# Kernel tuning notes

Hardware: AMD Instinct MI355X
Metric: run time of the kernel (lower is better)

## Reference

```python
import math
import jax, jax.numpy as jnp
from jax import lax
import numpy as np

D_MODEL = 2048
BATCH = 4
SEQ = 4096
DEPTH = 4
DEC_BATCH = 1
DEC_SEQ = 8192

HEAD_DIM = 64
A_HEADS = 8
A_KV = 2
A_HALF_WIN = 128
B_HEADS = 8
B_PATTERNS = ((128, 1), (512, 4), (2048, 16))
C_HEADS = 4
C_VDIM = 2 * HEAD_DIM
D_HEADS = 8
D_KV = 2
GRID_W = 64
ROPE_THETA = 10000.0
ROPE_PAIRS = HEAD_DIM // 4
QBLK = 128
NUM_BUCKETS = 32
RELPOS_MAX_DIST = 1024
N_BIAS_HEADS = A_HEADS + B_HEADS + C_HEADS
FF_DIM = -(-8 * D_MODEL // (3 * 256)) * 256
N_MOD = 6

SPLIT_SIZES = (
    A_HEADS * HEAD_DIM, A_KV * HEAD_DIM, A_KV * HEAD_DIM,
    B_HEADS * HEAD_DIM, B_HEADS * HEAD_DIM, B_HEADS * HEAD_DIM,
    C_HEADS * 2 * HEAD_DIM, C_HEADS * 2 * HEAD_DIM, C_HEADS * C_VDIM,
    D_HEADS * HEAD_DIM, D_KV * HEAD_DIM, D_KV * HEAD_DIM,
)
IN_WIDTH = sum(SPLIT_SIZES)
MIX_WIDTH = A_HEADS * HEAD_DIM + B_HEADS * HEAD_DIM + C_HEADS * C_VDIM + D_HEADS * HEAD_DIM
NEG_INF = -1e30


def rms_norm(x, g, eps=1e-6):
    xf = x.astype(jnp.float32)
    y = xf * lax.rsqrt(jnp.mean(xf * xf, axis=-1, keepdims=True) + eps)
    return (y * g.astype(jnp.float32)).astype(x.dtype)


def relpos_bucket(rel):
    half = NUM_BUCKETS // 2
    max_exact = half // 2
    n = jnp.abs(rel)
    nf = jnp.maximum(n, 1).astype(jnp.float32)
    large = max_exact + (jnp.log(nf / max_exact) / math.log(RELPOS_MAX_DIST / max_exact)
                         * (half - max_exact)).astype(jnp.int32)
    large = jnp.minimum(large, half - 1)
    return jnp.where(rel > 0, half, 0) + jnp.where(n < max_exact, n, large)


def relpos_bias(table, rel):
    return jnp.moveaxis(table[relpos_bucket(rel)].astype(jnp.float32), -1, 0)


def banded_attention(q, k, v, half_win, stride, bias_tab, sink=None):
    N, L, KV, G, d = q.shape
    blk = half_win
    nb = -(-L // blk)
    pad = nb * blk - L
    qb = jnp.pad(q, ((0, 0), (0, pad), (0, 0), (0, 0), (0, 0))).reshape(N, nb, blk, KV, G, d)

    def windows(t):
        tp = jnp.pad(t, ((0, 0), (blk, blk + pad), (0, 0), (0, 0))).reshape(N, nb + 2, blk, KV, t.shape[-1])
        return jnp.concatenate([tp[:, :-2], tp[:, 1:-1], tp[:, 2:]], axis=2)

    kw, vw = windows(k), windows(v)
    rel = jnp.arange(3 * blk)[None, :] - blk - jnp.arange(blk)[:, None]
    kpos = (jnp.arange(nb) * blk)[:, None, None] + jnp.arange(blk)[None, :, None] + rel[None]
    valid = (jnp.abs(rel) <= half_win)[None] & (kpos >= 0) & (kpos < L)
    bias = relpos_bias(bias_tab, rel * stride).reshape(KV, G, blk, 3 * blk)
    s = jnp.einsum('nbqhgd,nbkhd->nbhgqk', qb, kw, preferred_element_type=jnp.float32) * (d ** -0.5)
    s = jnp.where(valid[None, :, None, None], s + bias, NEG_INF)
    m = jnp.max(s, axis=-1, keepdims=True)
    if sink is not None:
        sk = sink.astype(jnp.float32).reshape(1, 1, KV, G, 1, 1)
        m = jnp.maximum(m, sk)
    p = jnp.exp(s - m)
    denom = jnp.sum(p, axis=-1, keepdims=True)
    if sink is not None:
        denom = denom + jnp.exp(sk - m)
    o = jnp.einsum('nbhgqk,nbkhe->nbqhge', (p / denom).astype(v.dtype), vw)
    lse = jnp.moveaxis((m + jnp.log(denom))[..., 0], -1, 2)
    o = o.reshape(N, nb * blk, KV, G, -1)[:, :L]
    lse = lse.reshape(N, nb * blk, KV, G)[:, :L]
    return o, lse


def to_strided(t, r):
    B, T = t.shape[:2]
    t = t.reshape(B, T // r, r, *t.shape[2:])
    return jnp.swapaxes(t, 1, 2).reshape(B * r, T // r, *t.shape[3:])


def from_strided(t, B):
    N, L = t.shape[:2]
    r = N // B
    t = t.reshape(B, r, L, *t.shape[2:])
    return jnp.swapaxes(t, 1, 2).reshape(B, L * r, *t.shape[3:])


def dilated_mixture(q, k, v, bias_tab):
    B = q.shape[0]
    outs, lses = [], []
    for window, r in B_PATTERNS:
        o, lse = banded_attention(to_strided(q, r)[:, :, :, None], to_strided(k, r), to_strided(v, r),
                                  window // (2 * r), r, bias_tab)
        outs.append(from_strided(o[:, :, :, 0], B))
        lses.append(from_strided(lse[..., 0], B))
    w = jax.nn.softmax(jnp.stack(lses), axis=0)
    out = jnp.einsum('pbth,pbthd->bthd', w, jnp.stack(outs).astype(jnp.float32))
    return out.astype(q.dtype)


def diff_attention(q, k, v, lam, bias_tab, subln_g, lam_init):
    B, T, H, _, d = q.shape
    nb = T // QBLK
    qb = jnp.moveaxis(q.reshape(B, nb, QBLK, H, 2, d), 1, 0)
    kpos = jnp.arange(T)

    def block(args):
        qblk, i = args
        rel = kpos[None, :] - (i * QBLK + jnp.arange(QBLK))[:, None]
        bias = relpos_bias(bias_tab, rel)
        s = jnp.einsum('bqhmd,bkhmd->bhmqk', qblk, k, preferred_element_type=jnp.float32) * (d ** -0.5)
        p = jax.nn.softmax(s + bias[None, :, None], axis=-1)
        a = p[:, :, 0] - lam * p[:, :, 1]
        return jnp.einsum('bhqk,bkhe->bqhe', a.astype(v.dtype), v)

    o = lax.map(block, (qb, jnp.arange(nb)))
    o = jnp.moveaxis(o, 0, 1).reshape(B, T, H, -1)
    return rms_norm(o, subln_g) * (1.0 - lam_init)


def dense_gqa(q, k, v):
    B, T, KV, G, d = q.shape
    nb = T // QBLK
    qb = jnp.moveaxis(q.reshape(B, nb, QBLK, KV, G, d), 1, 0)

    def block(qblk):
        s = jnp.einsum('bqhgd,bkhd->bhgqk', qblk, k, preferred_element_type=jnp.float32) * (d ** -0.5)
        p = jax.nn.softmax(s, axis=-1)
        return jnp.einsum('bhgqk,bkhd->bqhgd', p.astype(v.dtype), v)

    o = lax.map(block, qb)
    return jnp.moveaxis(o, 0, 1).reshape(B, T, KV * G * d)


def axial_rope_tables(T):
    rows = T // GRID_W
    r_idx, c_idx = jnp.meshgrid(jnp.arange(rows), jnp.arange(GRID_W), indexing='ij')
    pos = jnp.stack([r_idx.reshape(-1), c_idx.reshape(-1)], axis=-1).astype(jnp.float32)
    inv_freq = ROPE_THETA ** (-jnp.arange(ROPE_PAIRS, dtype=jnp.float32) / ROPE_PAIRS)
    ang = pos[:, :, None] * inv_freq
    return jnp.cos(ang), jnp.sin(ang)


def apply_axial_rope(x, cos, sin):
    xf = x.astype(jnp.float32).reshape(*x.shape[:-1], 2, 2, ROPE_PAIRS)
    x1, x2 = xf[..., 0, :], xf[..., 1, :]
    c, s = cos[:, None], sin[:, None]
    out = jnp.stack([x1 * c - x2 * s, x2 * c + x1 * s], axis=-2)
    return out.reshape(x.shape).astype(x.dtype)


def encoder_trunk(x, c, w_mod, b_mod, norm_mix, norm_ffn, w_in, w_out, qk_gain, sink_a,
                  relpos_table, diff_lambda, diff_subln, w_gate_up, w_down):
    B, T, _ = x.shape
    cos, sin = axial_rope_tables(T)
    tab_a = relpos_table[:, :A_HEADS]
    tab_b = relpos_table[:, A_HEADS:A_HEADS + B_HEADS]
    tab_c = relpos_table[:, A_HEADS + B_HEADS:]
    split_at = [int(i) for i in np.cumsum(SPLIT_SIZES)[:-1]]
    for l in range(DEPTH):
        mod = (jax.nn.silu(c) @ w_mod[l] + b_mod[l]).reshape(B, N_MOD, D_MODEL)[:, :, None, :]
        shift_m, scale_m, gate_m, shift_f, scale_f, gate_f = [mod[:, j] for j in range(N_MOD)]
        h = rms_norm(x, norm_mix[l]) * (1 + scale_m) + shift_m
        (qa, ka, va, qb, kb, vb, qc, kc, vc, qd, kd, vd) = jnp.split(h @ w_in[l], split_at, axis=-1)

        qa = rms_norm(qa.reshape(B, T, A_HEADS, HEAD_DIM), qk_gain[l, 0, 0]).reshape(
            B, T, A_KV, A_HEADS // A_KV, HEAD_DIM)
        ka = rms_norm(ka.reshape(B, T, A_KV, HEAD_DIM), qk_gain[l, 0, 1])
        out_a, _ = banded_attention(qa, ka, va.reshape(B, T, A_KV, HEAD_DIM), A_HALF_WIN, 1, tab_a,
                                    sink_a[l].reshape(A_KV, A_HEADS // A_KV))
        out_a = out_a.reshape(B, T, A_HEADS * HEAD_DIM)

        qb = rms_norm(qb.reshape(B, T, B_HEADS, HEAD_DIM), qk_gain[l, 1, 0])
        kb = rms_norm(kb.reshape(B, T, B_HEADS, HEAD_DIM), qk_gain[l, 1, 1])
        out_b = dilated_mixture(qb, kb, vb.reshape(B, T, B_HEADS, HEAD_DIM), tab_b).reshape(
            B, T, B_HEADS * HEAD_DIM)

        lam_init = 0.8 - 0.6 * math.exp(-0.3 * l)
        lv = diff_lambda[l].astype(jnp.float32)
        lam = jnp.exp(jnp.sum(lv[0] * lv[1])) - jnp.exp(jnp.sum(lv[2] * lv[3])) + lam_init
        qc = rms_norm(qc.reshape(B, T, C_HEADS, 2, HEAD_DIM), qk_gain[l, 2, 0])
        kc = rms_norm(kc.reshape(B, T, C_HEADS, 2, HEAD_DIM), qk_gain[l, 2, 1])
        out_c = diff_attention(qc, kc, vc.reshape(B, T, C_HEADS, C_VDIM), lam, tab_c, diff_subln[l],
                               lam_init).reshape(B, T, C_HEADS * C_VDIM)

        qd = apply_axial_rope(rms_norm(qd.reshape(B, T, D_HEADS, HEAD_DIM), qk_gain[l, 3, 0]), cos, sin)
        kd = apply_axial_rope(rms_norm(kd.reshape(B, T, D_KV, HEAD_DIM), qk_gain[l, 3, 1]), cos, sin)
        out_d = dense_gqa(qd.reshape(B, T, D_KV, D_HEADS // D_KV, HEAD_DIM), kd,
                          vd.reshape(B, T, D_KV, HEAD_DIM))

        mix = jnp.concatenate([out_a, out_b, out_c, out_d], axis=-1) @ w_out[l]
        x = x + gate_m * mix

        h = rms_norm(x, norm_ffn[l]) * (1 + scale_f) + shift_f
        g, u = jnp.split(h @ w_gate_up[l], 2, axis=-1)
        x = x + gate_f * ((jax.nn.silu(g) * u) @ w_down[l])
    return x


def setup_inputs(seed: int = 0) -> dict:
    key = jax.random.key(seed)
    ks = jax.random.split(key, 18)

    def nrm(k, shape, s):
        return jax.random.normal(k, shape, jnp.float32) * s

    b_mod = nrm(ks[5], (DEPTH, N_MOD, D_MODEL), 0.02)
    b_mod = b_mod.at[:, 2].add(1.0).at[:, 5].add(1.0).reshape(DEPTH, N_MOD * D_MODEL)
    return {
        "x_prompt": nrm(ks[0], (BATCH, SEQ, D_MODEL), 1.0),
        "x_sample": nrm(ks[1], (DEC_BATCH, DEC_SEQ, D_MODEL), 1.0),
        "c_prompt": nrm(ks[2], (BATCH, D_MODEL), 1.0),
        "c_sample": nrm(ks[3], (DEC_BATCH, D_MODEL), 1.0),
        "w_mod": nrm(ks[4], (DEPTH, D_MODEL, N_MOD * D_MODEL), 0.2 * D_MODEL ** -0.5),
        "b_mod": b_mod,
        "norm_mix": 1.0 + nrm(ks[6], (DEPTH, D_MODEL), 0.02),
        "norm_ffn": 1.0 + nrm(ks[7], (DEPTH, D_MODEL), 0.02),
        "w_in": nrm(ks[8], (DEPTH, D_MODEL, IN_WIDTH), D_MODEL ** -0.5),
        "w_out": nrm(ks[9], (DEPTH, MIX_WIDTH, D_MODEL), MIX_WIDTH ** -0.5),
        "qk_gain": 1.0 + nrm(ks[10], (DEPTH, 4, 2, HEAD_DIM), 0.02),
        "sink_a": nrm(ks[11], (DEPTH, A_HEADS), 0.5),
        "relpos_table": nrm(ks[12], (NUM_BUCKETS, N_BIAS_HEADS), 0.5),
        "diff_lambda": nrm(ks[13], (DEPTH, 4, HEAD_DIM), 0.1),
        "diff_subln": 1.0 + nrm(ks[14], (DEPTH, C_VDIM), 0.02),
        "w_gate_up": nrm(ks[15], (DEPTH, D_MODEL, 2 * FF_DIM), D_MODEL ** -0.5),
        "w_down": nrm(ks[16], (DEPTH, FF_DIM, D_MODEL), FF_DIM ** -0.5),
    }


def reference(x_prompt, x_sample, c_prompt, c_sample, w_mod, b_mod, norm_mix, norm_ffn, w_in, w_out,
              qk_gain, sink_a, relpos_table, diff_lambda, diff_subln, w_gate_up, w_down):
    weights = (w_mod, b_mod, norm_mix, norm_ffn, w_in, w_out, qk_gain, sink_a, relpos_table,
               diff_lambda, diff_subln, w_gate_up, w_down)
    y_prompt = encoder_trunk(x_prompt, c_prompt, *weights)
    y_sample = encoder_trunk(x_sample, c_sample, *weights)
    return (y_prompt, y_sample)
```

## Files before the change

kernel.hip:

```cpp
#include <hip/hip_runtime.h>
#include <cstdio>
#include <cstdint>

#ifndef MK_PER_PHASE
#define MK_PER_PHASE 0
#endif


#ifndef SKIP_PRO
#define SKIP_PRO 0
#endif
#ifndef SKIP_NORM
#define SKIP_NORM 0
#endif
#ifndef SKIP_GIN
#define SKIP_GIN 0
#endif
#ifndef SKIP_ATT
#define SKIP_ATT 0
#endif
#ifndef SKIP_CMB
#define SKIP_CMB 0
#endif
#ifndef SKIP_GOUT
// ... 99 lines not shown
    XcdBarrier b; b.bar = bar; b.x = xb_xcc_id(); b.st = st;
    if (threadIdx.x == 0) (void)xb_add(&bar[XB_XCNT(b.x)], 1u);
    return b;
}
__device__ __forceinline__ void xcd_barrier_complete(unsigned* bar, unsigned x, unsigned& nloc, unsigned& nx) {
    const unsigned G = gridDim.x * gridDim.y * gridDim.z;
    unsigned sum, cnt, mine, sp = 0u;
    for (;;) {
        sum = 0u; cnt = 0u; mine = 0u;
#pragma unroll
        for (unsigned j = 0; j < 16; ++j) { const unsigned c = xb_ld(&bar[XB_XCNT(j)]); sum += c; cnt += (c > 0u) ? 1u : 0u; mine = (j == x) ? c : mine; }
        if (sum == G) break;
        __builtin_amdgcn_s_sleep(1);
        if ((++sp & 255u) == 0u) { if (xb_ld(&bar[XB_TMO])) break; if (sp > XB_SPIN_CAP) { atomicAdd(&bar[XB_TMO], 1u); break; } }
    }
    nloc = mine > 0u ? mine : 1u; nx = cnt > 0u ? cnt : 1u;
}
__device__ __forceinline__ void xcd_barrier(const XcdBarrier& b) {
    asm volatile("s_waitcnt vmcnt(0)" ::: "memory");
    __syncthreads();
    if (threadIdx.x == 0) {
        unsigned* bar = b.bar;
        __builtin_amdgcn_s_waitcnt(0);
        unsigned nloc = b.st[0], nx = b.st[1];
        if (nloc == 0u) { xcd_barrier_complete(bar, b.x, nloc, nx); b.st[0] = nloc; b.st[1] = nx; }
        const unsigned old = xb_add(&bar[XB_XSUB(b.x)], 1u);
        const unsigned gen = old / nloc;
        if (old + 1u == (gen + 1u) * nloc) {
            __builtin_amdgcn_fence(__ATOMIC_RELEASE, "agent");
            asm volatile("s_waitcnt vmcnt(0)" ::: "memory");
            const unsigned og = xb_add(&bar[XB_TOP], 1u);
            const unsigned tg = og / nx;
            if (og + 1u == (tg + 1u) * nx) xb_add(&bar[XB_TOPGEN], 1u);
            else XB_SPIN(xb_ld(&bar[XB_TOPGEN]) == tg, bar);
            __builtin_amdgcn_fence(__ATOMIC_ACQUIRE, "agent");
            xb_add(&bar[XB_XGEN(b.x)], 1u);
            asm volatile("s_waitcnt vmcnt(0)" ::: "memory");
        } else {
            XB_SPIN(xb_ld(&bar[XB_XGEN(b.x)]) == gen, bar);
            __builtin_amdgcn_fence(__ATOMIC_ACQUIRE, "agent");
            asm volatile("s_waitcnt vmcnt(0)" ::: "memory");
        }
    }
    __syncthreads();
}

namespace pg8 {
constexpr int BM = 256, BK = 64, HALF = 128, HTB = HALF * BK * 2, STAGE_BYTES = 8 * HTB, NXCD = 8, WGM = 4;
__host__ __device__ __forceinline__ int lds_byte(int r, int c) { const int st = (r >> 4) * 2 + (c >> 5), rr = r & 15, cc = c & 31, ob = rr * 64 + cc * 2; return st * 1024 + (ob ^ (((ob >> 9) & 1) << 5)); }
__host__ __device__ __forceinline__ void stage_rc(int b, int& R, int& C) { const int st = b / 1024, sb = b % 1024, swz = sb ^ (((sb >> 9) & 1) << 5); R = (st >> 1) * 16 + swz / 64; C = (st & 1) * 32 + (swz % 64) / 2; }
struct Unit { int pm, pn; };
struct Gemm { const bf16* A; const bf16* Bt; int M, N, K; };
struct StaticOrder {
    int nM, nN, nwg, G, c;
    __host__ __device__ void init(int M_, int N_, int G_, int c_) { nM = M_ / BM; nN = N_ / BM; nwg = nM * nN; G = G_; c = c_; }
    __host__ __device__ bool next(int i, Unit& u) const {
        const long L = (long)i * G + c; if (L >= nwg) return false;
        int wgid = (int)L; { const int q = nwg / NXCD, r = nwg % NXCD, xcd = wgid % NXCD, off = wgid / NXCD; wgid = (xcd < r ? xcd * (q + 1) : r * (q + 1) + (xcd - r) * q) + off; }
        const int nig = WGM * nN, gid = wgid / nig, fm = gid * WGM, gsz = (nM - fm) < WGM ? (nM - fm) : WGM;
        u.pm = fm + ((wgid % nig) % gsz); u.pn = (wgid % nig) / gsz; return true;
    }
};
template <class Epi>
__device__ __forceinline__ void gemm_phase(LAS unsigned char* lds, const Gemm g, const StaticOrder& S, const Epi& E) {
    int tid = threadIdx.x; asm volatile("" : "+v"(tid));
    const int wid = __builtin_amdgcn_readfirstlane(tid >> 6), lane = tid & 63, wr = wid >> 2, wc = wid & 3, fr = lane & 15, fq = lane >> 4;
    const int K = g.K, nt = K / BK;
    unsigned voffA[2];
#pragma unroll
    for (int i = 0; i < 2; ++i) { int R, C; stage_rc(tid * 16 + i * 8192, R, C); voffA[i] = (unsigned)(R * K + C) * 2u; }
    const size_t kstep = (size_t)(BK * 2);
    const size_t hstep = (size_t)HALF * K * 2;
    const size_t tstep = 2 * hstep;
    const unsigned ldsw = (unsigned)wid * 1024u;
    const int aoff = lds_byte(wr * 64 + fr, fq * 8), boff = lds_byte(wc * 32 + fr, fq * 8);
#define PG8_SA(b, h) (((b) * 2 + (h)) * HTB)
#define PG8_SB(b, h) ((4 + (b) * 2 + (h)) * HTB)
#define PG8_STAGE(bufoff, gbase) do { _Pragma("unroll") for (int _i = 0; _i < 2; ++_i) \
        __builtin_amdgcn_global_load_lds((const unsigned*)((const char*)(gbase) + voffA[_i]), (LAS unsigned*)(lds + (bufoff) + ldsw + _i * 8192), 16, 0, 0); } while (0)
#define PG8_LDA(dst, b, h) do { _Pragma("unroll") for (int m = 0; m < 4; ++m) _Pragma("unroll") for (int k = 0; k < 2; ++k) dst[m][k] = *(const LAS bf16x8*)(lds + PG8_SA(b, h) + aoff + m * 2048 + k * 1024); } while (0)
#define PG8_LDB(dst, b, h) do { _Pragma("unroll") for (int n = 0; n < 2; ++n) _Pragma("unroll") for (int k = 0; k < 2; ++k) dst[n][k] = *(const LAS bf16x8*)(lds + PG8_SB(b, h) + boff + n * 2048 + k * 1024); } while (0)
#define PG8_MMA(ai, bj, At, Bt) do { __builtin_amdgcn_s_setprio(1); _Pragma("unroll") for (int m = 0; m < 4; ++m) _Pragma("unroll") for (int n = 0; n < 2; ++n) _Pragma("unroll") for (int k = 0; k < 2; ++k) \
        acc[ai][bj][m][n] = __builtin_amdgcn_mfma_f32_16x16x32_bf16(Bt[n][k], At[m][k], acc[ai][bj][m][n], 0, 0, 0); __builtin_amdgcn_s_setprio(0); } while (0)
#define PG8_WAIT_V(n) asm volatile("s_waitcnt vmcnt(" #n ")" ::: "memory")
#define PG8_WAIT_L(n) asm volatile("s_waitcnt lgkmcnt(" #n ")" ::: "memory")
#define PG8_BAR __builtin_amdgcn_s_barrier()
#define PG8_SCHED __builtin_amdgcn_sched_barrier(0)
    Unit cur, nxt; int ui = 0;
    if (!S.next(0, cur)) return;
    f32x4 acc[2][2][4][2];
#pragma unroll
    for (int a = 0; a < 2; ++a)
#pragma unroll
        for (int b = 0; b < 2; ++b)
#pragma unroll
            for (int m = 0; m < 4; ++m)
#pragma unroll
                for (int n = 0; n < 2; ++n) acc[a][b][m][n] = (f32x4){0.f, 0.f, 0.f, 0.f};
    bf16x8 At[4][2], B0[2][2], B1[2][2];
    const char* cA = (const char*)g.A + (size_t)cur.pm * tstep; const char* cB = (const char*)g.Bt + (size_t)cur.pn * tstep;
    PG8_STAGE(PG8_SB(0, 0), cB); PG8_STAGE(PG8_SB(0, 1), cB + hstep); PG8_STAGE(PG8_SA(0, 0), cA); PG8_STAGE(PG8_SA(0, 1), cA + hstep);
    if (wr == 1) PG8_BAR;
    PG8_WAIT_V(2); PG8_BAR;
    PG8_STAGE(PG8_SB(1, 0), cB + kstep); PG8_STAGE(PG8_SA(1, 0), cA + kstep); PG8_STAGE(PG8_SB(1, 1), cB + hstep + kstep);
    PG8_WAIT_V(6); PG8_BAR;
    for (;;) {
        const bool has_next = S.next(ui + 1, nxt);
        const char* nA = has_next ? (const char*)g.A + (size_t)nxt.pm * tstep : cA; const char* nB = has_next ? (const char*)g.Bt + (size_t)nxt.pn * tstep : cB;
        for (int t = 0; t < nt; t += 2) {
            const bool last = (t == nt - 2);
            const char* a1 = cA + (size_t)(t + 1) * kstep;
            const char* a2 = last ? nA : cA + (size_t)(t + 2) * kstep; const char* b2 = last ? nB : cB + (size_t)(t + 2) * kstep;
            const char* a3 = a2 + kstep; const char* b3 = b2 + kstep;
            PG8_LDB(B0, 0, 0); PG8_LDB(B1, 0, 1); PG8_SCHED; PG8_LDA(At, 0, 0); PG8_STAGE(PG8_SA(1, 1), a1 + hstep);
            PG8_WAIT_V(8); PG8_WAIT_L(0); PG8_BAR; PG8_MMA(0, 0, At, B0); PG8_MMA(0, 1, At, B1); PG8_BAR; PG8_SCHED;
            PG8_LDA(At, 0, 1); PG8_STAGE(PG8_SB(0, 0), b2); PG8_STAGE(PG8_SB(0, 1), b2 + hstep); PG8_STAGE(PG8_SA(0, 0), a2);
            PG8_WAIT_V(8); PG8_WAIT_L(0); PG8_BAR; PG8_MMA(1, 0, At, B0); PG8_MMA(1, 1, At, B1); PG8_BAR; PG8_SCHED;
            PG8_LDB(B0, 1, 0); PG8_LDB(B1, 1, 1); PG8_SCHED; PG8_LDA(At, 1, 0); PG8_STAGE(PG8_SA(0, 1), a2 + hstep);
            PG8_WAIT_V(8); PG8_WAIT_L(0); PG8_BAR; PG8_MMA(0, 0, At, B0); PG8_MMA(0, 1, At, B1); PG8_BAR; PG8_SCHED;
            PG8_LDA(At, 1, 1); PG8_STAGE(PG8_SB(1, 0), b3); PG8_STAGE(PG8_SB(1, 1), b3 + hstep); PG8_STAGE(PG8_SA(1, 0), a3);
            PG8_WAIT_V(8); PG8_WAIT_L(0); PG8_BAR; PG8_MMA(1, 0, At, B0); PG8_MMA(1, 1, At, B1); PG8_BAR; PG8_SCHED;
        }
        if (wr == 0) PG8_BAR;
        E(acc, cur, wr, wc, fr, fq);
        if (!has_next) break;
#pragma unroll
        for (int a = 0; a < 2; ++a)
#pragma unroll
            for (int b = 0; b < 2; ++b)
#pragma unroll
                for (int m = 0; m < 4; ++m)
#pragma unroll
                    for (int n = 0; n < 2; ++n) acc[a][b][m][n] = (f32x4){0.f, 0.f, 0.f, 0.f};
        cur = nxt; cA = nA; cB = nB; ++ui;
        if (wr == 1) PG8_BAR;
    }
    PG8_WAIT_V(0);
    PG8_BAR;
#undef PG8_SA
#undef PG8_SB
#undef PG8_STAGE
#undef PG8_LDA
#undef PG8_LDB
#undef PG8_MMA
#undef PG8_WAIT_V
#undef PG8_WAIT_L
#undef PG8_BAR
#undef PG8_SCHED
}

struct EpiQKV {
    bf16* O; const float* gains  ; const float2* rope  ;
    __device__ __forceinline__ void operator()(f32x4 (&acc)[2][2][4][2], const Unit& u, int wr, int wc, int fr, int fq) const {
        const int hg = u.pn * 4 + wc;
        int gi = -1; bool isq = false, rp = false;
        if (hg < 8) { gi = 0; isq = true; } else if (hg < 10) gi = 1; else if (hg < 12) gi = -1;
        else if (hg < 20) { gi = 2; isq = true; } else if (hg < 28) gi = 3; else if (hg < 36) gi = -1;
        else if (hg < 44) { gi = 4; isq = true; } else if (hg < 52) gi = 5; else if (hg < 60) gi = -1;
        else if (hg < 68) { gi = 6; isq = true; rp = true; } else if (hg < 70) { gi = 7; rp = true; }
        f32x4 gv[2][2];
#pragma unroll
        for (int bj = 0; bj < 2; ++bj)
#pragma unroll
            for (int n = 0; n < 2; ++n) { gv[bj][n] = (gi >= 0) ? *(const f32x4*)(gains + gi * 64 + 32 * (fq & 1) + 16 * n + 8 * (fq >> 1) + 4 * bj) : (f32x4){1.f, 1.f, 1.f, 1.f}; if (isq) gv[bj][n] = gv[bj][n] * QSCALE; }
#pragma unroll
        for (int ai = 0; ai < 2; ++ai)
#pragma unroll
            for (int m = 0; m < 4; ++m) {
                const int row = u.pm * BM + ai * HALF + wr * 64 + m * 16 + fr;
                f32x4 v[2][2];
#pragma unroll
                for (int bj = 0; bj < 2; ++bj)
#pragma unroll
                    for (int n = 0; n < 2; ++n) v[bj][n] = acc[ai][bj][m][n];
                float rstd = 1.f;
                if (gi >= 0) {
                    float ss = 0.f;
#pragma unroll
                    for (int bj = 0; bj < 2; ++bj)
#pragma unroll
                        for (int n = 0; n < 2; ++n) ss += (v[bj][n][0] * v[bj][n][0] + v[bj][n][1] * v[bj][n][1]) + (v[bj][n][2] * v[bj][n][2] + v[bj][n][3] * v[bj][n][3]);
                    ss += __shfl_xor(ss, 16); ss += __shfl_xor(ss, 32);
                    rstd = __builtin_amdgcn_rsqf(ss * (1.0f / 64.0f) + 1e-6f);
                }
#pragma unroll
                for (int bj = 0; bj < 2; ++bj)
#pragma unroll
                    for (int n = 0; n < 2; ++n) v[bj][n] = v[bj][n] * (gv[bj][n] * rstd);
                if (rp) {
                    const int t = pos_of_row(row);
                    const int pos = (fq & 1) ? (t & 63) : (t >> 6);
#pragma unroll
                    for (int bj = 0; bj < 2; ++bj) {
                        const float2* rp_ = rope + pos * 16 + 8 * (fq >> 1) + 4 * bj;
                        const f32x4 cs0 = *(const f32x4*)rp_, cs1 = *(const f32x4*)(rp_ + 2);
                        const float c[4] = {cs0[0], cs0[2], cs1[0], cs1[2]}, s[4] = {cs0[1], cs0[3], cs1[1], cs1[3]};
#pragma unroll
                        for (int i = 0; i < 4; ++i) { const float x1 = v[bj][0][i], x2 = v[bj][1][i]; v[bj][0][i] = x1 * c[i] - x2 * s[i]; v[bj][1][i] = x2 * c[i] + x1 * s[i]; }
                    }
                }
                bf16* rowp = O + (size_t)row * INW + hg * 64 + 32 * (fq & 1) + 8 * (fq >> 1);
#pragma unroll
                for (int n = 0; n < 2; ++n) { u32x4 w; w.x = cvtpk(v[0][n][0], v[0][n][1]); w.y = cvtpk(v[0][n][2], v[0][n][3]); w.z = cvtpk(v[1][n][0], v[1][n][1]); w.w = cvtpk(v[1][n][2], v[1][n][3]);
                    *(u32x4*)(rowp + 16 * n) = w; }
            }
    }
};
struct EpiResid {
    void* dst; const void* srcp; const void* srcs;
    const float* gate  ; float gsc; int src_f32, dst_f32, pad_;
    __device__ __forceinline__ void operator()(f32x4 (&acc)[2][2][4][2], const Unit& u, int wr, int wc, int fr, int fq) const {
        const int b = seq_of_row(u.pm * BM);
        const int col0 = u.pn * BM + wc * 32 + fq * 8;
        const float* gvec = gate + (size_t)b * (6 * DM) + col0;
        f32x4 gv[2][2];
#pragma unroll
        for (int bj = 0; bj < 2; ++bj)
#pragma unroll
            for (int n = 0; n < 2; ++n) gv[bj][n] = *(const f32x4*)(gvec + bj * HALF + n * 4) * gsc;
#pragma unroll
        for (int am = 0; am < 4; ++am) {
            const int ai = am >> 1;
            f32x4 xv[2][2][2];
#pragma unroll
            for (int mm = 0; mm < 2; ++mm) { const int m = (am & 1) * 2 + mm; const int row = u.pm * BM + ai * HALF + wr * 64 + m * 16 + fr;
                const size_t eo = ((row < MP) ? (size_t)row : (size_t)(row - MP)) * DM + col0;
                if (src_f32) { const float* rp = (const float*)((row < MP) ? srcp : srcs) + eo;
#pragma unroll
                    for (int bj = 0; bj < 2; ++bj)
#pragma unroll
                        for (int n = 0; n < 2; ++n) xv[mm][bj][n] = *(const f32x4*)(rp + bj * HALF + n * 4); }
                else { const bf16* rp = (const bf16*)((row < MP) ? srcp : srcs) + eo;
#pragma unroll
                    for (int bj = 0; bj < 2; ++bj) { const u32x4 w = *(const u32x4*)(rp + bj * HALF);
                        xv[mm][bj][0] = (f32x4){__uint_as_float(w.x << 16), __uint_as_float(w.x & 0xffff0000u), __uint_as_float(w.y << 16), __uint_as_float(w.y & 0xffff0000u)};
                        xv[mm][bj][1] = (f32x4){__uint_as_float(w.z << 16), __uint_as_float(w.z & 0xffff0000u), __uint_as_float(w.w << 16), __uint_as_float(w.w & 0xffff0000u)}; } }
            }
#pragma unroll
            for (int mm = 0; mm < 2; ++mm) { const int m = (am & 1) * 2 + mm; const size_t eo = (size_t)(u.pm * BM + ai * HALF + wr * 64 + m * 16 + fr) * DM + col0;
#pragma unroll
                for (int bj = 0; bj < 2; ++bj) { const f32x4 x0 = xv[mm][bj][0] + gv[bj][0] * acc[ai][bj][m][0], x1 = xv[mm][bj][1] + gv[bj][1] * acc[ai][bj][m][1];
                    if (dst_f32) { *(f32x4*)((float*)dst + eo + bj * HALF) = x0; *(f32x4*)((float*)dst + eo + bj * HALF + 4) = x1; }
                    else { u32x4 w; w.x = cvtpk(x0[0], x0[1]); w.y = cvtpk(x0[2], x0[3]); w.z = cvtpk(x1[0], x1[1]); w.w = cvtpk(x1[2], x1[3]); *(u32x4*)((bf16*)dst + eo + bj * HALF) = w; } }
            }
            asm volatile("" ::: "memory");
        }
    }
};
struct EpiSwiglu {
    bf16* O;
    __device__ __forceinline__ void operator()(f32x4 (&acc)[2][2][4][2], const Unit& u, int wr, int wc, int fr, int fq) const {
#pragma unroll
        for (int ai = 0; ai < 2; ++ai)
#pragma unroll
            for (int m = 0; m < 4; ++m) {
                const int row = u.pm * BM + ai * HALF + wr * 64 + m * 16 + fr;
                float a[2][4];
#pragma unroll
                for (int bj = 0; bj < 2; ++bj)
#pragma unroll
                    for (int i = 0; i < 4; ++i) { const float gg = acc[ai][bj][m][0][i], uu = acc[ai][bj][m][1][i]; a[bj][i] = gg * uu * __builtin_amdgcn_rcpf(1.0f + __builtin_amdgcn_exp2f(-gg * LOG2E)); }
                u32x4 w; w.x = cvtpk(a[0][0], a[0][1]); w.y = cvtpk(a[0][2], a[0][3]); w.z = cvtpk(a[1][0], a[1][1]); w.w = cvtpk(a[1][2], a[1][3]);
                *(u32x4*)(O + (size_t)row * FF + u.pn * 128 + wc * 32 + fq * 8) = w;
            }
    }
};
}

namespace att {
constexpr int A_K = 0, A_V = 24576, A_WSF = 73728, A_LUT = 75776, A_END = 92416;
constexpr int LUTW = 1025, LUTC = 512;
struct AU {
    const bf16* q; const bf16* k; const bf16* v; long rs;
    int q0, kv0, nt;
    int W, hcol, rmul;
    void* o; long ors;
    float* lse; long lrs;
    int sink4, has_sink;
    float mfix; int res;
    int wsh, of32;
};
__device__ __forceinline__ int crow(int r, int hi) { return (r & 3) + 8 * (r >> 2) + 4 * hi; }
__device__ __forceinline__ void glds16(const void* gsrc, unsigned lds_dst) { unsigned keep;
    asm volatile("s_mov_b32 %0, m0\n\ts_mov_b32 m0, %2\n\ts_nop 0\n\tglobal_load_lds_dwordx4 %1, off\n\ts_mov_b32 m0, %0" : "=&s"(keep) : "v"(gsrc), "s"(lds_dst) : "memory"); }
#define LDS_ADDR(p) ((unsigned)__builtin_amdgcn_readfirstlane((int)(unsigned)(size_t)(p)))
__device__ __forceinline__ int t5_bucket(int rel) {
    const int n = rel < 0 ? -rel : rel;
    const int v = n < 8 ? n : 8 + (n >= 15) + (n >= 27) + (n >= 50) + (n >= 91) + (n >= 166) + (n >= 305) + (n >= 559);
    return v + (rel > 0 ? 16 : 0);
}
template <int MODE>
__device__ __forceinline__ void attn_dense(const AU& u, LAS unsigned char* lds, const float* __restrict__ relpos) {
    constexpr int DV = (MODE == 1) ? 128 : 64, NDB = DV / 32, VSLOT = 64 * DV * 2, NVP = DV / 64;
    constexpr int CL = 656;
    constexpr int A_Vx = (MODE == 2) ? 49152 : A_V, A_WSFx = (MODE == 2) ? 98304 : A_WSF, A_LUTx = (MODE == 2) ? 100352 : A_LUT;
    constexpr float THR = 8.0f;
    int tid = threadIdx.x; asm volatile("" : "+v"(tid));
    const int lane = tid & 63, r32 = lane & 31, hi = lane >> 5; const int wid = __builtin_amdgcn_readfirstlane(tid >> 6);
    const bf16* ksrc = u.k + (long)(u.kv0 + lane) * u.rs + wid * 8;
    const bf16* vsrc = u.v + (long)(u.kv0 + 16 * (wid & 3) + (lane >> 2)) * u.rs + (wid >> 2) * 32 + (lane & 3) * 8;
    const long tstride = 64 * u.rs;
#define DN_DMA_K(t, slot) glds16(ksrc + (long)(t) * tstride, LDS_ADDR(lds + A_K + (slot) * 8192 + wid * 1024))
#define DN_DMA_V(t, slot) do { \
      glds16(vsrc + (long)(t) * tstride, LDS_ADDR(lds + A_Vx + (slot) * VSLOT + wid * 1024)); \
      if (DV == 128) glds16(vsrc + (long)(t) * tstride + 64, LDS_ADDR(lds + A_Vx + (slot) * VSLOT + (wid + 8) * 1024)); \
    } while (0)
    const bool res = (MODE == 2) && (u.res != 0);
    if (res) { for (int j = 0; j < u.nt; ++j) { DN_DMA_K(j, j); DN_DMA_V(j, j); } }
    else { DN_DMA_K(0, 0); DN_DMA_V(0, 0); DN_DMA_K(1, 1); DN_DMA_K(2, 2); }
    LAS float* lut = (LAS float*)(lds + A_LUTx);
    LAS float* wsf = (LAS float*)(lds + A_WSFx) + wid * 64;
    const int gh = (MODE == 2) ? (wid >> u.wsh) : 0;
    const int qw = (MODE == 2) ? (u.q0 + 32 * (wid & ((1 << u.wsh) - 1))) : (u.q0 + wid * 32);
    bf16x8 qr[4];
    { const bf16* qp = u.q + (long)(qw + r32) * u.rs + hi * 8 + 64 * gh;
#pragma unroll
      for (int d0 = 0; d0 < 4; ++d0) qr[d0] = *(const bf16x8*)(qp + d0 * 16); }
    float bL = 0.f, bR = 0.f;
    if (MODE == 1) {
        float tv[3];
#pragma unroll
        for (int k = 0; k < 3; ++k) { const int i = tid + 512 * k; tv[k] = (i < 2 * CL + 1) ? relpos[t5_bucket(i - CL) * 20 + u.hcol] : 0.f; }
        bL = relpos[15 * 20 + u.hcol] * LOG2E; bR = relpos[31 * 20 + u.hcol] * LOG2E;
#pragma unroll
        for (int k = 0; k < 3; ++k) { const int i = tid + 512 * k; if (i < 2 * CL + 1) lut[i] = tv[k] * LOG2E; }
    }
    if (MODE == 2) {
        const int ng = 8 >> u.wsh;
        const int nv = 2 * u.W + 1;
        float tv[3]; int ti[3];
#pragma unroll
        for (int k = 0; k < 3; ++k) { const int j = tid + 512 * k; const int gg = j / nv, rel = (j % nv) - u.W; ti[k] = (j < ng * nv) ? gg * LUTW + rel + LUTC : -1;
            tv[k] = (j < ng * nv) ? relpos[t5_bucket(rel * u.rmul) * 20 + u.hcol + gg] : 0.f; }
        for (int i = tid; i < ng * LUTW; i += 512) { const int rel = (i % LUTW) - LUTC; const int ar = rel < 0 ? -rel : rel; if (ar > u.W) lut[i] = NEG_BIG; }
#pragma unroll
        for (int k = 0; k < 3; ++k) if (ti[k] >= 0) lut[ti[k]] = tv[k] * LOG2E;
        lut += gh * LUTW;
    }
    const int tlo_ = (qw - u.W - u.kv0) > 0 ? ((qw - u.W - u.kv0) >> 6) : 0;
    const int ta = res ? (tlo_ < u.nt - u.res ? tlo_ : u.nt - u.res) : 0;
    const int nt = res ? u.res : u.nt;
    const int ntd = res ? 0 : u.nt;
    const int kv0w = u.kv0 + 64 * ta;
#define SBAR() __builtin_amdgcn_sched_barrier(0)
#define PIN(x) asm volatile("" : "+v"(x))
#define EX2(v) __builtin_amdgcn_exp2f(v)
#define MFMA32(a, b, c) __builtin_amdgcn_mfma_f32_32x32x16_bf16(a, b, c, 0, 0, 0)
#define DN_KLOAD2(Ks_, j) do { kf[2 * (j)] = *(const LAS bf16x8*)((Ks_) + (j) * 2048); kf[2 * (j) + 1] = *(const LAS bf16x8*)((Ks_) + (j) * 2048 + 512); } while (0)
#define DN_VFRAG(dst, Vs_, db, ks) do { \
      const s16x4 lo_ = __builtin_bit_cast(s16x4, __builtin_amdgcn_ds_read_tr16_b64_v4i16((LAS s16x4*)((Vs_) + ((db) * 4 + (ks)) * 1024))); \
      const s16x4 hh_ = __builtin_bit_cast(s16x4, __builtin_amdgcn_ds_read_tr16_b64_v4i16((LAS s16x4*)((Vs_) + ((db) * 4 + (ks)) * 1024 + 512))); \
      dst = (bf16x8){lo_[0], lo_[1], lo_[2], lo_[3], hh_[0], hh_[1], hh_[2], hh_[3]}; } while (0)
#define DN_KIND(t_) ((MODE == 1) ? ((kv0w + 64 * (t_) + 63 - qw <= -559) ? 2 : (kv0w + 64 * (t_) - qw - 31 >= 559) ? 3 : 1) : (MODE == 2) ? 1 : 0)
#define DN_BIAS(S0, S1, t_) do { const LAS float* lp_ = lut + (kv0w + 64 * (t_) - (qw + r32) + 4 * hi + ((MODE == 2) ? LUTC : CL)); \
      _Pragma("unroll") for (int r = 0; r < 16; ++r) { S0[r] += lp_[(r & 3) + 8 * (r >> 2)]; S1[r] += lp_[32 + (r & 3) + 8 * (r >> 2)]; } } while (0)
#define MX3(a, b, c) __builtin_fmaxf(__builtin_fmaxf((a), (b)), (c))
#define DN_ROWMAX(rm_, S0, S1) do { float ra_ = MX3(S0[0], S0[1], S1[0]), rb_ = MX3(S0[2], S0[3], S1[1]); ra_ = MX3(ra_, S1[2], S1[3]); \
      _Pragma("unroll") for (int r = 4; r < 16; r += 4) { ra_ = MX3(ra_, S0[r], S0[r + 1]); rb_ = MX3(rb_, S0[r + 2], S0[r + 3]); ra_ = MX3(ra_, S1[r], S1[r + 1]); rb_ = MX3(rb_, S1[r + 2], S1[r + 3]); } \
      rm_ = __builtin_fmaxf(ra_, rb_); rm_ = __builtin_fmaxf(rm_, __shfl_xor(rm_, 32)); } while (0)
#define PKW(P, B) cvtpk(P[B], P[(B) + 1])
    const int koff = hi * 1024 + r32 * 16;
    const int voff = ((lane >> 4) & 1) * 32 + (lane & 3) * 8 + (4 * hi + ((lane & 15) >> 2)) * 64;
    const float mfix = u.mfix;
    float l_run = 0.f, cb_cur = 0.f;
    f32x16 o[NDB];
#pragma unroll
    for (int db = 0; db < NDB; ++db)
#pragma unroll
        for (int r = 0; r < 16; ++r) o[db][r] = 0.f;
    f32x16 negm;
    const f32x16 zero16 = {0.f, 0.f, 0.f, 0.f, 0.f, 0.f, 0.f, 0.f, 0.f, 0.f, 0.f, 0.f, 0.f, 0.f, 0.f, 0.f};
#define CINIT ((MODE != 1) ? negm : zero16)
#pragma unroll
    for (int r = 0; r < 16; ++r) negm[r] = -mfix;
    asm volatile("" : "+v"(negm));
    bf16x8 kf[8];
    u32x4 pw0, pw1, pw2, pw3;
    f32x16 pA0, pA1, pB0, pB1;
    asm volatile("s_waitcnt vmcnt(0) lgkmcnt(0)" ::: "memory");
    __builtin_amdgcn_s_barrier();
    asm volatile("" ::: "memory");
#define DN_SETCB(t_) do { const int kind_ = DN_KIND(t_); const float cbn_ = (kind_ == 2) ? bL : (kind_ == 3) ? bR : 0.f; \
        if (MODE == 1) cb_cur = cbn_; } while (0)
    {
        const LAS unsigned char* Ks = lds + A_K + ta * 8192 + koff;
        DN_KLOAD2(Ks, 0); DN_KLOAD2(Ks, 1); DN_KLOAD2(Ks, 2); DN_KLOAD2(Ks, 3);
        DN_SETCB(0);
        pA0 = MFMA32(kf[0], qr[0], CINIT); pA1 = MFMA32(kf[1], qr[0], CINIT);
#pragma unroll
        for (int d0 = 1; d0 < 4; ++d0) { pA0 = MFMA32(kf[2 * d0], qr[d0], pA0); pA1 = MFMA32(kf[2 * d0 + 1], qr[d0], pA1); }
        if (MODE != 0 && DN_KIND(0) == 1) DN_BIAS(pA0, pA1, 0);
// ... 352 lines not shown
                    att::attn_dense<2>(u, lds, relpos);
                }
            }
        }
        SEAM(p0 + 2);
        if (IN(p0 + 3) && !SKIP_CMB) for (int rep = 0; rep < REP_CMB; ++rep) {
            int lane = threadIdx.x & 63; asm volatile("" : "+v"(lane));
            const float lam_init = 0.8f - 0.6f * expf(-0.3f * (float)l);
            const float* dl = a.in[I_DLAM] + l * 256;
            const float s1 = wave_sum(dl[lane] * dl[64 + lane]), s2 = wave_sum(dl[128 + lane] * dl[192 + lane]);
            const float lam = expf(s1) - expf(s2) + lam_init;
            const float* sub = a.in[I_DSUB] + l * 128;
            const int hC = lane >> 4, dC = (lane & 15) * 8, hB = lane >> 3, dB = (lane & 7) * 8;
            const f32x4 sg0 = *(const f32x4*)(sub + dC) * (1.0f - lam_init), sg1 = *(const f32x4*)(sub + dC + 4) * (1.0f - lam_init);
            for (int r = gw; r < M; r += NGW) {
                { const bf16* p0_ = CSC + ((size_t)r * 8 + hC * 2) * 128 + dC; const u32x4 w0 = __builtin_nontemporal_load((const u32x4*)p0_), w1 = __builtin_nontemporal_load((const u32x4*)(p0_ + 128));
                  float a[8];
#pragma unroll
                  for (int j = 0; j < 4; ++j) { a[2 * j] = __uint_as_float(w0[j] << 16) - lam * __uint_as_float(w1[j] << 16); a[2 * j + 1] = __uint_as_float(w0[j] & 0xffff0000u) - lam * __uint_as_float(w1[j] & 0xffff0000u); }
                  float ss = 0.f;
#pragma unroll
                  for (int j = 0; j < 8; ++j) ss += a[j] * a[j];
                  ss += __shfl_xor(ss, 1); ss += __shfl_xor(ss, 2); ss += __shfl_xor(ss, 4); ss += __shfl_xor(ss, 8);
                  const float rstd = 1.0f / sqrtf(ss * (1.0f / 128.0f) + 1e-6f);
                  u32x4 w; w.x = cvtpk(a[0] * rstd * sg0[0], a[1] * rstd * sg0[1]); w.y = cvtpk(a[2] * rstd * sg0[2], a[3] * rstd * sg0[3]);
                  w.z = cvtpk(a[4] * rstd * sg1[0], a[5] * rstd * sg1[1]); w.w = cvtpk(a[6] * rstd * sg1[2], a[7] * rstd * sg1[3]);
                  *(u32x4*)(MIX + (size_t)r * DM + 1024 + hC * 128 + dC) = w; }
                { const float e0 = BLSE[((size_t)0 * M + r) * 8 + hB], e1 = BLSE[((size_t)1 * M + r) * 8 + hB], e2 = BLSE[((size_t)2 * M + r) * 8 + hB];
                  const float mx = fmaxf(e0, fmaxf(e1, e2));
                  float w0 = __builtin_amdgcn_exp2f(e0 - mx), w1 = __builtin_amdgcn_exp2f(e1 - mx), w2 = __builtin_amdgcn_exp2f(e2 - mx);
                  const float iw = 1.0f / (w0 + w1 + w2); w0 *= iw; w1 *= iw; w2 *= iw;
                  const u32x4 q0_ = __builtin_nontemporal_load((const u32x4*)(BSC + ((size_t)0 * M + r) * 512 + hB * 64 + dB)), q1_ = __builtin_nontemporal_load((const u32x4*)(BSC + ((size_t)1 * M + r) * 512 + hB * 64 + dB)), q2_ = __builtin_nontemporal_load((const u32x4*)(BSC + ((size_t)2 * M + r) * 512 + hB * 64 + dB));
                  u32x4 w;
#pragma unroll
                  for (int j = 0; j < 4; ++j) {
                      const float lo = __uint_as_float(q0_[j] << 16) * w0 + __uint_as_float(q1_[j] << 16) * w1 + __uint_as_float(q2_[j] << 16) * w2;
                      const float hi2 = __uint_as_float(q0_[j] & 0xffff0000u) * w0 + __uint_as_float(q1_[j] & 0xffff0000u) * w1 + __uint_as_float(q2_[j] & 0xffff0000u) * w2;
                      w[j] = cvtpk(lo, hi2); }
                  *(u32x4*)(MIX + (size_t)r * DM + 512 + hB * 64 + dB) = w; }
            }
        }
        SEAM(p0 + 3);
        if (IN(p0 + 4) && !SKIP_GOUT) for (int rep = 0; rep < REP_GRES; ++rep) {
            pg8::Gemm g{MIX, Wout_t + (size_t)l * DM * DM, M, DM, DM}; pg8::StaticOrder S; S.init(M, DM, G, bx);
            const int s32 = (l == 0 && rep == 0) ? 1 : 0;
            pg8::EpiResid E{XB, s32 ? (const void*)a.in[I_XP] : (const void*)XB, s32 ? (const void*)a.in[I_XS] : (const void*)(XB + (size_t)MP * DM), modl + 2 * DM, rep == 0 ? 1.0f : 0.0f, s32, 0, 0};
            pg8::gemm_phase<pg8::EpiResid>(lds, g, S, E);
        }
        SEAM(p0 + 4);
        if (IN(p0 + 5) && !SKIP_NORM) { for (int rep = 0; rep < REP_NORM; ++rep) NORM_PHASE(1); }
        SEAM(p0 + 5);
        if (IN(p0 + 6) && !SKIP_GGU) for (int rep = 0; rep < REP_GGU; ++rep) {
            pg8::Gemm g{Hb, Wgu_t + (size_t)l * 2 * FF * DM, M, 2 * FF, DM}; pg8::StaticOrder S; S.init(M, 2 * FF, G, bx);
            pg8::EpiSwiglu E{ACT};
            pg8::gemm_phase<pg8::EpiSwiglu>(lds, g, S, E);
        }
        SEAM(p0 + 6);
        if (IN(p0 + 7) && !SKIP_GDN) for (int rep = 0; rep < REP_GRES; ++rep) {
            pg8::Gemm g{ACT, Wdn_t + (size_t)l * DM * FF, M, DM, FF}; pg8::StaticOrder S; S.init(M, DM, G, bx);
            const int d32 = (l + 1 == DEPTH) ? 1 : 0;
            pg8::EpiResid E{d32 ? (void*)X : (void*)XB, XB, XB + (size_t)MP * DM, modl + 5 * DM, rep == 0 ? 1.0f : 0.0f, 0, d32, 0};
            pg8::gemm_phase<pg8::EpiResid>(lds, g, S, E);
        }
        SEAM(p0 + 7);
    }
#undef IN
#undef SEAM
#undef NORM_PHASE
}

extern "C" void kernel_launch(void* const* d_in, const int* in_sizes, int n_in, void* d_out, int out_size, void* d_ws, size_t ws_size, hipStream_t stream) {
    static int grid = 0;
    if (grid == 0) {
        if (n_in != 17 || out_size != M * DM || ws_size < WS_END) { fprintf(stderr, "kernel_launch: unexpected shapes (n_in %d out %d ws %zu)\n", n_in, out_size, ws_size); grid = -1; return; }
        int dev = 0, cus = 0, per_cu = 0;
        if (hipGetDevice(&dev) != hipSuccess || hipDeviceGetAttribute(&cus, hipDeviceAttributeMultiprocessorCount, dev) != hipSuccess) { grid = -1; return; }
        if (hipFuncSetAttribute((const void*)mega_fwd, hipFuncAttributeMaxDynamicSharedMemorySize, LDS_BYTES) != hipSuccess) { fprintf(stderr, "kernel_launch: hipFuncSetAttribute failed\n"); grid = -1; return; }
        if (hipOccupancyMaxActiveBlocksPerMultiprocessor(&per_cu, (const void*)mega_fwd, 512, LDS_BYTES) != hipSuccess || per_cu < 1) { fprintf(stderr, "kernel_launch: occupancy query says %d\n", per_cu); }
        (void)hipGetLastError();
        grid = cus;
    }
    if (grid < 0) return;
    (void)hipMemsetAsync((char*)d_ws + WS_CTL, 0, CTL_ZERO_BYTES, stream);
    Args a{};
    for (int i = 0; i < 17; ++i) a.in[i] = (const float*)d_in[i];
    a.out = (float*)d_out; a.ws = (unsigned char*)d_ws;
    const int NPH = 1 + 8 * DEPTH;
#if MK_PER_PHASE
    for (int p = 0; p < NPH; ++p) { a.ph_lo = p; a.ph_hi = p + 1; hipLaunchKernelGGL(mega_fwd, dim3(grid), dim3(512), LDS_BYTES, stream, a); }
#else
    a.ph_lo = 0; a.ph_hi = NPH;
    hipLaunchKernelGGL(mega_fwd, dim3(grid), dim3(512), LDS_BYTES, stream, a);
#endif
}
```

Baseline: 11.71 ms.

## Split SwiGLU GEMM tail wave into half-tiles across paired workgroups

When the up/gate GEMM's tile count leaves a remainder of exactly half the grid, the last partial wave is split so two workgroups each compute one half of the N tile (gate/up column halves), skipping loads and MFMAs for the other half. This balances the tail wave across all workgroups instead of leaving half the grid idle. The attention LUT fill is also simplified into a direct strided loop placed before the Q loads. It adds template specializations and a narrower epilogue store, and depends on the grid size matching the remainder condition.

```diff
diff --git a/kernel.hip b/kernel.hip
--- a/kernel.hip
+++ b/kernel.hip
@@ -175,16 +175,16 @@
 struct Unit { int pm, pn; };
 struct Gemm { const bf16* A; const bf16* Bt; int M, N, K; };
 struct StaticOrder {
-    int nM, nN, nwg, G, c;
-    __host__ __device__ void init(int M_, int N_, int G_, int c_) { nM = M_ / BM; nN = N_ / BM; nwg = nM * nN; G = G_; c = c_; }
+    int nM, nN, nwg, G, c, lim;
+    __host__ __device__ void init(int M_, int N_, int G_, int c_) { nM = M_ / BM; nN = N_ / BM; nwg = nM * nN; G = G_; c = c_; lim = nwg; }
     __host__ __device__ bool next(int i, Unit& u) const {
-        const long L = (long)i * G + c; if (L >= nwg) return false;
+        const long L = (long)i * G + c; if (L >= lim) return false;
         int wgid = (int)L; { const int q = nwg / NXCD, r = nwg % NXCD, xcd = wgid % NXCD, off = wgid / NXCD; wgid = (xcd < r ? xcd * (q + 1) : r * (q + 1) + (xcd - r) * q) + off; }
         const int nig = WGM * nN, gid = wgid / nig, fm = gid * WGM, gsz = (nM - fm) < WGM ? (nM - fm) : WGM;
         u.pm = fm + ((wgid % nig) % gsz); u.pn = (wgid % nig) / gsz; return true;
     }
 };
-template <class Epi>
+template <class Epi, int HSEL = -1>
 __device__ __forceinline__ void gemm_phase(LAS unsigned char* lds, const Gemm g, const StaticOrder& S, const Epi& E) {
     int tid = threadIdx.x; asm volatile("" : "+v"(tid));
     const int wid = __builtin_amdgcn_readfirstlane(tid >> 6), lane = tid & 63, wr = wid >> 2, wc = wid & 3, fr = lane & 15, fq = lane >> 4;
@@ -207,6 +207,7 @@
         acc[ai][bj][m][n] = __builtin_amdgcn_mfma_f32_16x16x32_bf16(Bt[n][k], At[m][k], acc[ai][bj][m][n], 0, 0, 0); __builtin_amdgcn_s_setprio(0); } while (0)
 #define PG8_WAIT_V(n) asm volatile("s_waitcnt vmcnt(" #n ")" ::: "memory")
 #define PG8_WAIT_L(n) asm volatile("s_waitcnt lgkmcnt(" #n ")" ::: "memory")
+#define PG8_WAIT_VL do { if (HSEL < 0) PG8_WAIT_V(8); else PG8_WAIT_V(6); } while (0)
 #define PG8_BAR __builtin_amdgcn_s_barrier()
 #define PG8_SCHED __builtin_amdgcn_sched_barrier(0)
     Unit cur, nxt; int ui = 0;
@@ -222,11 +223,11 @@
                 for (int n = 0; n < 2; ++n) acc[a][b][m][n] = (f32x4){0.f, 0.f, 0.f, 0.f};
     bf16x8 At[4][2], B0[2][2], B1[2][2];
     const char* cA = (const char*)g.A + (size_t)cur.pm * tstep; const char* cB = (const char*)g.Bt + (size_t)cur.pn * tstep;
-    PG8_STAGE(PG8_SB(0, 0), cB); PG8_STAGE(PG8_SB(0, 1), cB + hstep); PG8_STAGE(PG8_SA(0, 0), cA); PG8_STAGE(PG8_SA(0, 1), cA + hstep);
+    if (HSEL != 1) PG8_STAGE(PG8_SB(0, 0), cB); if (HSEL != 0) PG8_STAGE(PG8_SB(0, 1), cB + hstep); PG8_STAGE(PG8_SA(0, 0), cA); PG8_STAGE(PG8_SA(0, 1), cA + hstep);
     if (wr == 1) PG8_BAR;
     PG8_WAIT_V(2); PG8_BAR;
-    PG8_STAGE(PG8_SB(1, 0), cB + kstep); PG8_STAGE(PG8_SA(1, 0), cA + kstep); PG8_STAGE(PG8_SB(1, 1), cB + hstep + kstep);
-    PG8_WAIT_V(6); PG8_BAR;
+    if (HSEL != 1) PG8_STAGE(PG8_SB(1, 0), cB + kstep); PG8_STAGE(PG8_SA(1, 0), cA + kstep); if (HSEL != 0) PG8_STAGE(PG8_SB(1, 1), cB + hstep + kstep);
+    if (HSEL < 0) PG8_WAIT_V(6); else PG8_WAIT_V(4); PG8_BAR;
     for (;;) {
         const bool has_next = S.next(ui + 1, nxt);
         const char* nA = has_next ? (const char*)g.A + (size_t)nxt.pm * tstep : cA; const char* nB = has_next ? (const char*)g.Bt + (size_t)nxt.pn * tstep : cB;
@@ -235,14 +236,14 @@
             const char* a1 = cA + (size_t)(t + 1) * kstep;
             const char* a2 = last ? nA : cA + (size_t)(t + 2) * kstep; const char* b2 = last ? nB : cB + (size_t)(t + 2) * kstep;
             const char* a3 = a2 + kstep; const char* b3 = b2 + kstep;
-            PG8_LDB(B0, 0, 0); PG8_LDB(B1, 0, 1); PG8_SCHED; PG8_LDA(At, 0, 0); PG8_STAGE(PG8_SA(1, 1), a1 + hstep);
-            PG8_WAIT_V(8); PG8_WAIT_L(0); PG8_BAR; PG8_MMA(0, 0, At, B0); PG8_MMA(0, 1, At, B1); PG8_BAR; PG8_SCHED;
-            PG8_LDA(At, 0, 1); PG8_STAGE(PG8_SB(0, 0), b2); PG8_STAGE(PG8_SB(0, 1), b2 + hstep); PG8_STAGE(PG8_SA(0, 0), a2);
-            PG8_WAIT_V(8); PG8_WAIT_L(0); PG8_BAR; PG8_MMA(1, 0, At, B0); PG8_MMA(1, 1, At, B1); PG8_BAR; PG8_SCHED;
-            PG8_LDB(B0, 1, 0); PG8_LDB(B1, 1, 1); PG8_SCHED; PG8_LDA(At, 1, 0); PG8_STAGE(PG8_SA(0, 1), a2 + hstep);
-            PG8_WAIT_V(8); PG8_WAIT_L(0); PG8_BAR; PG8_MMA(0, 0, At, B0); PG8_MMA(0, 1, At, B1); PG8_BAR; PG8_SCHED;
-            PG8_LDA(At, 1, 1); PG8_STAGE(PG8_SB(1, 0), b3); PG8_STAGE(PG8_SB(1, 1), b3 + hstep); PG8_STAGE(PG8_SA(1, 0), a3);
-            PG8_WAIT_V(8); PG8_WAIT_L(0); PG8_BAR; PG8_MMA(1, 0, At, B0); PG8_MMA(1, 1, At, B1); PG8_BAR; PG8_SCHED;
+            if (HSEL != 1) PG8_LDB(B0, 0, 0); if (HSEL != 0) PG8_LDB(B1, 0, 1); PG8_SCHED; PG8_LDA(At, 0, 0); PG8_STAGE(PG8_SA(1, 1), a1 + hstep);
+            PG8_WAIT_VL; PG8_WAIT_L(0); PG8_BAR; if (HSEL != 1) PG8_MMA(0, 0, At, B0); if (HSEL != 0) PG8_MMA(0, 1, At, B1); PG8_BAR; PG8_SCHED;
+            PG8_LDA(At, 0, 1); if (HSEL != 1) PG8_STAGE(PG8_SB(0, 0), b2); if (HSEL != 0) PG8_STAGE(PG8_SB(0, 1), b2 + hstep); PG8_STAGE(PG8_SA(0, 0), a2);
+            PG8_WAIT_VL; PG8_WAIT_L(0); PG8_BAR; if (HSEL != 1) PG8_MMA(1, 0, At, B0); if (HSEL != 0) PG8_MMA(1, 1, At, B1); PG8_BAR; PG8_SCHED;
+            if (HSEL != 1) PG8_LDB(B0, 1, 0); if (HSEL != 0) PG8_LDB(B1, 1, 1); PG8_SCHED; PG8_LDA(At, 1, 0); PG8_STAGE(PG8_SA(0, 1), a2 + hstep);
+            PG8_WAIT_VL; PG8_WAIT_L(0); PG8_BAR; if (HSEL != 1) PG8_MMA(0, 0, At, B0); if (HSEL != 0) PG8_MMA(0, 1, At, B1); PG8_BAR; PG8_SCHED;
+            PG8_LDA(At, 1, 1); if (HSEL != 1) PG8_STAGE(PG8_SB(1, 0), b3); if (HSEL != 0) PG8_STAGE(PG8_SB(1, 1), b3 + hstep); PG8_STAGE(PG8_SA(1, 0), a3);
+            PG8_WAIT_VL; PG8_WAIT_L(0); PG8_BAR; if (HSEL != 1) PG8_MMA(1, 0, At, B0); if (HSEL != 0) PG8_MMA(1, 1, At, B1); PG8_BAR; PG8_SCHED;
         }
         if (wr == 0) PG8_BAR;
         E(acc, cur, wr, wc, fr, fq);
@@ -268,6 +269,7 @@
 #undef PG8_MMA
 #undef PG8_WAIT_V
 #undef PG8_WAIT_L
+#undef PG8_WAIT_VL
 #undef PG8_BAR
 #undef PG8_SCHED
 }
@@ -371,7 +373,7 @@
     }
 };
 struct EpiSwiglu {
-    bf16* O;
+    bf16* O; int hsel, pad_;
     __device__ __forceinline__ void operator()(f32x4 (&acc)[2][2][4][2], const Unit& u, int wr, int wc, int fr, int fq) const {
 #pragma unroll
         for (int ai = 0; ai < 2; ++ai)
@@ -384,7 +386,10 @@
 #pragma unroll
                     for (int i = 0; i < 4; ++i) { const float gg = acc[ai][bj][m][0][i], uu = acc[ai][bj][m][1][i]; a[bj][i] = gg * uu * __builtin_amdgcn_rcpf(1.0f + __builtin_amdgcn_exp2f(-gg * LOG2E)); }
                 u32x4 w; w.x = cvtpk(a[0][0], a[0][1]); w.y = cvtpk(a[0][2], a[0][3]); w.z = cvtpk(a[1][0], a[1][1]); w.w = cvtpk(a[1][2], a[1][3]);
-                *(u32x4*)(O + (size_t)row * FF + u.pn * 128 + wc * 32 + fq * 8) = w;
+                bf16* op_ = O + (size_t)row * FF + u.pn * 128 + wc * 32 + fq * 8;
+                if (hsel < 0) *(u32x4*)op_ = w;
+                else if (hsel == 0) *(u32x2*)op_ = (u32x2){w.x, w.y};
+                else *(u32x2*)(op_ + 4) = (u32x2){w.z, w.w};
             }
     }
 };
@@ -433,33 +438,23 @@
     else { DN_DMA_K(0, 0); DN_DMA_V(0, 0); DN_DMA_K(1, 1); DN_DMA_K(2, 2); }
     LAS float* lut = (LAS float*)(lds + A_LUTx);
     LAS float* wsf = (LAS float*)(lds + A_WSFx) + wid * 64;
+    float bL = 0.f, bR = 0.f;
+    if (MODE == 1) {
+        for (int i = tid; i < 2 * CL + 1; i += 512) lut[i] = relpos[t5_bucket(i - CL) * 20 + u.hcol] * LOG2E;
+        bL = relpos[15 * 20 + u.hcol] * LOG2E; bR = relpos[31 * 20 + u.hcol] * LOG2E;
+    }
     const int gh = (MODE == 2) ? (wid >> u.wsh) : 0;
+    if (MODE == 2) {
+        const int ng = 8 >> u.wsh;
+        for (int i = tid; i < ng * LUTW; i += 512) { const int gg = i / LUTW, rel = (i % LUTW) - LUTC; const int ar = rel < 0 ? -rel : rel;
+            lut[i] = (ar > u.W) ? NEG_BIG : relpos[t5_bucket(rel * u.rmul) * 20 + u.hcol + gg] * LOG2E; }
+        lut += gh * LUTW;
+    }
     const int qw = (MODE == 2) ? (u.q0 + 32 * (wid & ((1 << u.wsh) - 1))) : (u.q0 + wid * 32);
     bf16x8 qr[4];
     { const bf16* qp = u.q + (long)(qw + r32) * u.rs + hi * 8 + 64 * gh;
 #pragma unroll
       for (int d0 = 0; d0 < 4; ++d0) qr[d0] = *(const bf16x8*)(qp + d0 * 16); }
-    float bL = 0.f, bR = 0.f;
-    if (MODE == 1) {
-        float tv[3];
-#pragma unroll
-        for (int k = 0; k < 3; ++k) { const int i = tid + 512 * k; tv[k] = (i < 2 * CL + 1) ? relpos[t5_bucket(i - CL) * 20 + u.hcol] : 0.f; }
-        bL = relpos[15 * 20 + u.hcol] * LOG2E; bR = relpos[31 * 20 + u.hcol] * LOG2E;
-#pragma unroll
-        for (int k = 0; k < 3; ++k) { const int i = tid + 512 * k; if (i < 2 * CL + 1) lut[i] = tv[k] * LOG2E; }
-    }
-    if (MODE == 2) {
-        const int ng = 8 >> u.wsh;
-        const int nv = 2 * u.W + 1;
-        float tv[3]; int ti[3];
-#pragma unroll
-        for (int k = 0; k < 3; ++k) { const int j = tid + 512 * k; const int gg = j / nv, rel = (j % nv) - u.W; ti[k] = (j < ng * nv) ? gg * LUTW + rel + LUTC : -1;
-            tv[k] = (j < ng * nv) ? relpos[t5_bucket(rel * u.rmul) * 20 + u.hcol + gg] : 0.f; }
-        for (int i = tid; i < ng * LUTW; i += 512) { const int rel = (i % LUTW) - LUTC; const int ar = rel < 0 ? -rel : rel; if (ar > u.W) lut[i] = NEG_BIG; }
-#pragma unroll
-        for (int k = 0; k < 3; ++k) if (ti[k] >= 0) lut[ti[k]] = tv[k] * LOG2E;
-        lut += gh * LUTW;
-    }
     const int tlo_ = (qw - u.W - u.kv0) > 0 ? ((qw - u.W - u.kv0) >> 6) : 0;
     const int ta = res ? (tlo_ < u.nt - u.res ? tlo_ : u.nt - u.res) : 0;
     const int nt = res ? u.res : u.nt;
@@ -918,8 +913,18 @@
         SEAM(p0 + 5);
         if (IN(p0 + 6) && !SKIP_GGU) for (int rep = 0; rep < REP_GGU; ++rep) {
             pg8::Gemm g{Hb, Wgu_t + (size_t)l * 2 * FF * DM, M, 2 * FF, DM}; pg8::StaticOrder S; S.init(M, 2 * FF, G, bx);
-            pg8::EpiSwiglu E{ACT};
-            pg8::gemm_phase<pg8::EpiSwiglu>(lds, g, S, E);
+            const int nfull = S.nwg / G, rem_ = S.nwg % G;
+            if (2 * rem_ == G) {
+                S.lim = nfull * G;
+                pg8::EpiSwiglu E{ACT, -1, 0};
+                pg8::gemm_phase<pg8::EpiSwiglu>(lds, g, S, E);
+                pg8::StaticOrder S2; S2.init(M, 2 * FF, 1 << 28, nfull * G + (bx >> 1));
+                pg8::EpiSwiglu E2{ACT, bx & 1, 0};
+                if (bx & 1) pg8::gemm_phase<pg8::EpiSwiglu, 1>(lds, g, S2, E2); else pg8::gemm_phase<pg8::EpiSwiglu, 0>(lds, g, S2, E2);
+            } else {
+                pg8::EpiSwiglu E{ACT, -1, 0};
+                pg8::gemm_phase<pg8::EpiSwiglu>(lds, g, S, E);
+            }
         }
         SEAM(p0 + 6);
         if (IN(p0 + 7) && !SKIP_GDN) for (int rep = 0; rep < REP_GRES; ++rep) {
```

New measurement: 11.69 ms. No clear change (-0.1%).
